# Kernel optimization log

Hardware: AMD Instinct MI355X
Metric: run time of the kernel (lower is better)

Reference implementation:

```python
import math
import jax, jax.numpy as jnp
from jax import lax
import numpy as np

D_MODEL = 1024
BATCH = 8
SEQ = 2048
DEPTH = 2

CHUNK = 64
Q_BLOCK = 128
EPS = 1e-6

MLA_HEADS = 8
MLA_NOPE = 64
MLA_ROPE = 32
MLA_V = 64
MLA_Q_RANK = 256
MLA_KV_RANK = 128
MLA_WIDTH = MLA_HEADS * MLA_V
MLA_QK_DIM = MLA_NOPE + MLA_ROPE
ROPE_THETA = 10000.0

FOX_HEADS = 8
FOX_HEAD_DIM = 64
FOX_WIDTH = FOX_HEADS * FOX_HEAD_DIM

S5_WIDTH = 512
S5_GROUP = 16
S5_GROUPS = S5_WIDTH // S5_GROUP
S5_STATE = 64
DT_MIN = 1e-3
DT_MAX = 1e-1

BRANCH_WIDTH = MLA_WIDTH + FOX_WIDTH + S5_WIDTH
IN_SPLITS = (MLA_Q_RANK, MLA_KV_RANK, MLA_ROPE,
             FOX_WIDTH, FOX_WIDTH, FOX_WIDTH, FOX_HEADS,
             S5_WIDTH,
             MLA_WIDTH, FOX_WIDTH, S5_WIDTH,
             D_MODEL, D_MODEL, D_MODEL)
IN_WIDTH = MLA_Q_RANK + MLA_KV_RANK + MLA_ROPE + 3 * FOX_WIDTH + FOX_HEADS + S5_WIDTH + BRANCH_WIDTH + 3 * D_MODEL


def rmsnorm(x, g):
    xf = x.astype(jnp.float32)
    y = xf * lax.rsqrt(jnp.mean(xf * xf, axis=-1, keepdims=True) + EPS)
    return (y * g.astype(jnp.float32)).astype(x.dtype)


def rope_tables(positions, dtype):
    inv = 1.0 / (ROPE_THETA ** (jnp.arange(0, MLA_ROPE, 2, dtype=jnp.float32) / MLA_ROPE))
    ang = positions.astype(jnp.float32)[..., None] * inv
    return jnp.cos(ang).astype(dtype)[:, :, None, :], jnp.sin(ang).astype(dtype)[:, :, None, :]


def apply_rope(x, cos, sin):
    x1, x2 = jnp.split(x, 2, axis=-1)
    return jnp.concatenate([x1 * cos - x2 * sin, x1 * sin + x2 * cos], axis=-1)


def swept_attention(q, k, v, scale, chunk_causal, cum_logf=None):
    S = q.shape[1]
    outs = []
    for i in range(S // Q_BLOCK):
        q0, q1 = i * Q_BLOCK, (i + 1) * Q_BLOCK
        kv_end = q1
        logits = jnp.einsum('bqhd,bkhd->bhqk', q[:, q0:q1], k[:, :kv_end]).astype(jnp.float32) * scale
        qpos = jnp.arange(q0, q1)[:, None]
        kpos = jnp.arange(kv_end)[None, :]
        if chunk_causal:
            allowed = (kpos // CHUNK) <= (qpos // CHUNK)
        else:
            allowed = kpos <= qpos
        if cum_logf is not None:
            c_q = jnp.transpose(cum_logf[:, q0:q1], (0, 2, 1))[..., :, None]
            c_k = jnp.transpose(cum_logf[:, :kv_end], (0, 2, 1))[..., None, :]
            logits = logits + (c_q - c_k)
        logits = jnp.where(allowed, logits, -jnp.inf)
        p = jax.nn.softmax(logits, axis=-1).astype(v.dtype)
        outs.append(jnp.einsum('bhqk,bkhd->bqhd', p, v[:, :kv_end]))
    return jnp.concatenate(outs, axis=1)


def mla_branch(cq, ckv, kpe, cos, sin, q_a_norm, w_q_up, kv_a_norm, w_kv_up, q_norm, k_norm):
    Bsz, S, _ = cq.shape
    q = (rmsnorm(cq, q_a_norm) @ w_q_up).reshape(Bsz, S, MLA_HEADS, MLA_QK_DIM)
    q_nope, q_pe = jnp.split(q, [MLA_NOPE], axis=-1)
    kv = (rmsnorm(ckv, kv_a_norm) @ w_kv_up).reshape(Bsz, S, MLA_HEADS, MLA_NOPE + MLA_V)
    k_nope, v = jnp.split(kv, [MLA_NOPE], axis=-1)
    k_pe = apply_rope(kpe[:, :, None, :], cos, sin)
    q = jnp.concatenate([q_nope, apply_rope(q_pe, cos, sin)], axis=-1)
    k = jnp.concatenate([k_nope, jnp.broadcast_to(k_pe, (Bsz, S, MLA_HEADS, MLA_ROPE))], axis=-1)
    q = rmsnorm(q, q_norm)
    k = rmsnorm(k, k_norm)
    y = swept_attention(q, k, v, 1.0 / math.sqrt(MLA_QK_DIM), chunk_causal=True)
    return y.reshape(Bsz, S, MLA_WIDTH)


def fox_branch(fq, fk, fv, ff, b_f, q_norm, k_norm):
    Bsz, S, _ = fq.shape
    q = rmsnorm(fq.reshape(Bsz, S, FOX_HEADS, FOX_HEAD_DIM), q_norm)
    k = rmsnorm(fk.reshape(Bsz, S, FOX_HEADS, FOX_HEAD_DIM), k_norm)
    v = fv.reshape(Bsz, S, FOX_HEADS, FOX_HEAD_DIM)
    log_f = jax.nn.log_sigmoid(ff.astype(jnp.float32) + b_f.astype(jnp.float32))
    cum = jnp.cumsum(log_f, axis=1)
    y = swept_attention(q, k, v, 1.0 / math.sqrt(FOX_HEAD_DIM), chunk_causal=False, cum_logf=cum)
    return y.reshape(Bsz, S, FOX_WIDTH)


def _ssm_combine(e1, e2):
    a1r, a1i, b1r, b1i = e1
    a2r, a2i, b2r, b2i = e2
    return (a2r * a1r - a2i * a1i,
            a2r * a1i + a2i * a1r,
            a2r * b1r - a2i * b1i + b2r,
            a2r * b1i + a2i * b1r + b2i)


def s5_branch(u, lam_re, lam_im, log_dt, b_re, b_im, c_re, c_im, d_skip, w_glu, b_glu):
    Bsz, S, _ = u.shape
    uf = u.astype(jnp.float32).reshape(Bsz, S, S5_GROUPS, S5_GROUP)
    dt = jnp.exp(log_dt.astype(jnp.float32))[:, None]
    lr = lam_re.astype(jnp.float32)
    li = lam_im.astype(jnp.float32)
    mag = jnp.exp(lr * dt)
    a_re = mag * jnp.cos(li * dt)
    a_im = mag * jnp.sin(li * dt)
    den = lr * lr + li * li
    f_re = ((a_re - 1.0) * lr + a_im * li) / den
    f_im = (a_im * lr - (a_re - 1.0) * li) / den
    br = b_re.astype(jnp.float32)
    bi = b_im.astype(jnp.float32)
    bb_re = f_re[..., None] * br - f_im[..., None] * bi
    bb_im = f_re[..., None] * bi + f_im[..., None] * br
    bu_re = jnp.einsum('bsgc,gnc->bsgn', uf, bb_re)
    bu_im = jnp.einsum('bsgc,gnc->bsgn', uf, bb_im)
    a_re_full = jnp.broadcast_to(a_re, bu_re.shape)
    a_im_full = jnp.broadcast_to(a_im, bu_re.shape)
    _, _, x_re, x_im = lax.associative_scan(_ssm_combine, (a_re_full, a_im_full, bu_re, bu_im), axis=1)
    y = (jnp.einsum('bsgn,gcn->bsgc', x_re, c_re.astype(jnp.float32))
         - jnp.einsum('bsgn,gcn->bsgc', x_im, c_im.astype(jnp.float32)))
    y = (y + d_skip.astype(jnp.float32).reshape(S5_GROUPS, S5_GROUP) * uf).reshape(Bsz, S, S5_WIDTH)
    z = jax.nn.gelu(y)
    z = z * jax.nn.sigmoid(z @ w_glu.astype(jnp.float32) + b_glu.astype(jnp.float32))
    return z.astype(u.dtype)


def hybrid_layer(x, cos, sin, norm_g, w_in,
                 mla_q_a_norm, mla_w_q_up, mla_kv_a_norm, mla_w_kv_up, mla_q_norm, mla_k_norm,
                 fox_b_f, fox_q_norm, fox_k_norm,
                 s5_lambda_re, s5_lambda_im, s5_log_dt, s5_b_re, s5_b_im, s5_c_re, s5_c_im,
                 s5_d, s5_w_glu, s5_b_glu, w_branch_out, w_out):
    h = rmsnorm(x, norm_g)
    proj = h @ w_in
    offsets = np.cumsum(IN_SPLITS)[:-1].tolist()
    (cq, ckv, kpe, fq, fk, fv, ff, s5u,
     g_mla, g_fox, g_s5, m_mla, m_fox, m_s5) = jnp.split(proj, offsets, axis=-1)

    y_mla = mla_branch(cq, ckv, kpe, cos, sin, mla_q_a_norm, mla_w_q_up,
                       mla_kv_a_norm, mla_w_kv_up, mla_q_norm, mla_k_norm)
    y_fox = fox_branch(fq, fk, fv, ff, fox_b_f, fox_q_norm, fox_k_norm)
    y_s5 = s5_branch(s5u, s5_lambda_re, s5_lambda_im, s5_log_dt, s5_b_re, s5_b_im,
                     s5_c_re, s5_c_im, s5_d, s5_w_glu, s5_b_glu)

    wo_mla, wo_fox, wo_s5 = jnp.split(w_branch_out, [MLA_WIDTH, MLA_WIDTH + FOX_WIDTH], axis=0)
    o_mla = (y_mla * jax.nn.silu(g_mla)) @ wo_mla
    o_fox = (y_fox * jax.nn.silu(g_fox)) @ wo_fox
    o_s5 = (y_s5 * jax.nn.silu(g_s5)) @ wo_s5
    merged = jax.nn.sigmoid(m_mla) * o_mla + jax.nn.sigmoid(m_fox) * o_fox + jax.nn.sigmoid(m_s5) * o_s5
    return x + merged @ w_out


def setup_inputs(seed: int = 0) -> dict:
    key = jax.random.key(seed)
    ks = jax.random.split(key, 32)
    f32 = jnp.float32

    def nrm(k, shape, scale):
        return jax.random.normal(k, shape, f32) * scale

    def gain(k, shape):
        return 1.0 + 0.02 * jax.random.normal(k, shape, f32)

    L = DEPTH
    x = jax.random.normal(ks[0], (BATCH, SEQ, D_MODEL), f32)
    start = jax.random.randint(ks[1], (BATCH, 1), 0, 4096, dtype=jnp.int32)
    positions = start + jnp.arange(SEQ, dtype=jnp.int32)[None, :]
    n_idx = jnp.arange(S5_STATE, dtype=f32)
    log_dt = jax.random.uniform(ks[17], (L, S5_GROUPS), f32, math.log(DT_MIN), math.log(DT_MAX))
    return {
        "x": x,
        "positions": positions,
        "norm_g": gain(ks[2], (L, D_MODEL)),
        "w_in": nrm(ks[3], (L, D_MODEL, IN_WIDTH), D_MODEL ** -0.5),
        "mla_q_a_norm": gain(ks[4], (L, MLA_Q_RANK)),
        "mla_w_q_up": nrm(ks[5], (L, MLA_Q_RANK, MLA_HEADS * MLA_QK_DIM), MLA_Q_RANK ** -0.5),
        "mla_kv_a_norm": gain(ks[6], (L, MLA_KV_RANK)),
        "mla_w_kv_up": nrm(ks[7], (L, MLA_KV_RANK, MLA_HEADS * (MLA_NOPE + MLA_V)), MLA_KV_RANK ** -0.5),
        "mla_q_norm": gain(ks[8], (L, MLA_QK_DIM)),
        "mla_k_norm": gain(ks[9], (L, MLA_QK_DIM)),
        "fox_b_f": 1.0 + 0.5 * jax.random.normal(ks[10], (L, FOX_HEADS), f32),
        "fox_q_norm": gain(ks[11], (L, FOX_HEAD_DIM)),
        "fox_k_norm": gain(ks[12], (L, FOX_HEAD_DIM)),
        "s5_lambda_re": -0.5 * (1.0 + 0.02 * jax.random.normal(ks[13], (L, S5_GROUPS, S5_STATE), f32)),
        "s5_lambda_im": math.pi * n_idx + 0.01 * jax.random.normal(ks[14], (L, S5_GROUPS, S5_STATE), f32),
        "s5_log_dt": log_dt,
        "s5_b_re": nrm(ks[15], (L, S5_GROUPS, S5_STATE, S5_GROUP), (2.0 * S5_GROUP) ** -0.5),
        "s5_b_im": nrm(ks[16], (L, S5_GROUPS, S5_STATE, S5_GROUP), (2.0 * S5_GROUP) ** -0.5),
        "s5_c_re": nrm(ks[18], (L, S5_GROUPS, S5_GROUP, S5_STATE), (2.0 * S5_STATE) ** -0.5),
        "s5_c_im": nrm(ks[19], (L, S5_GROUPS, S5_GROUP, S5_STATE), (2.0 * S5_STATE) ** -0.5),
        "s5_d": nrm(ks[20], (L, S5_WIDTH), 1.0),
        "s5_w_glu": nrm(ks[21], (L, S5_WIDTH, S5_WIDTH), S5_WIDTH ** -0.5),
        "s5_b_glu": nrm(ks[22], (L, S5_WIDTH), 0.02),
        "w_branch_out": nrm(ks[23], (L, BRANCH_WIDTH, D_MODEL), MLA_WIDTH ** -0.5),
        "w_out": nrm(ks[24], (L, D_MODEL, D_MODEL), D_MODEL ** -0.5),
    }


def reference(x, positions, norm_g, w_in,
              mla_q_a_norm, mla_w_q_up, mla_kv_a_norm, mla_w_kv_up, mla_q_norm, mla_k_norm,
              fox_b_f, fox_q_norm, fox_k_norm,
              s5_lambda_re, s5_lambda_im, s5_log_dt, s5_b_re, s5_b_im, s5_c_re, s5_c_im,
              s5_d, s5_w_glu, s5_b_glu, w_branch_out, w_out):
    cos, sin = rope_tables(positions, x.dtype)
    h = x
    for l in range(DEPTH):
        h = hybrid_layer(h, cos, sin, norm_g[l], w_in[l],
                         mla_q_a_norm[l], mla_w_q_up[l], mla_kv_a_norm[l], mla_w_kv_up[l],
                         mla_q_norm[l], mla_k_norm[l],
                         fox_b_f[l], fox_q_norm[l], fox_k_norm[l],
                         s5_lambda_re[l], s5_lambda_im[l], s5_log_dt[l], s5_b_re[l], s5_b_im[l],
                         s5_c_re[l], s5_c_im[l], s5_d[l], s5_w_glu[l], s5_b_glu[l],
                         w_branch_out[l], w_out[l])
    return h
```

## Files before the change

kernel.hip:

```cpp
#include <hip/hip_runtime.h>
#include <hip/hip_cooperative_groups.h>
#include <cstdint>
#include <cstdio>
namespace cg = cooperative_groups;

#ifndef MK_LAUNCHES
#define MK_LAUNCHES 1
#endif
#ifndef USE_XCD_BAR
#define USE_XCD_BAR 1
#endif

#define LAS __attribute__((address_space(3)))
typedef unsigned short bf16_t;
typedef short bf16x8 __attribute__((ext_vector_type(8)));
typedef short s16x4 __attribute__((ext_vector_type(4)));
typedef float f32x2 __attribute__((ext_vector_type(2)));
typedef float f32x4 __attribute__((ext_vector_type(4)));
typedef float f32x16 __attribute__((ext_vector_type(16)));
typedef unsigned u32x2 __attribute__((ext_vector_type(2)));
typedef unsigned u32x4 __attribute__((ext_vector_type(4)));

constexpr int T_ = 16384, S_ = 2048, NB_ = 8, DM = 1024, NL = 2;
constexpr int NPROJ = 2560;
// ... 127 lines not shown
            PG8_WAIT_V(8); PG8_WAIT_L(0); PG8_BAR; PG8_MMA(1, 0, At, B0); PG8_MMA(1, 1, At, B1); PG8_BAR; PG8_SCHED;
            PG8_LDB(B0, 1, 0); PG8_LDB(B1, 1, 1); PG8_SCHED; PG8_LDA(At, 1, 0); PG8_STAGE(PG8_SA(0, 1), a2 + hstepA, voffA);
            PG8_WAIT_V(8); PG8_WAIT_L(0); PG8_BAR; PG8_MMA(0, 0, At, B0); PG8_MMA(0, 1, At, B1); PG8_BAR; PG8_SCHED;
            PG8_LDA(At, 1, 1); PG8_STAGE(PG8_SB(1, 0), b3, voffB); PG8_STAGE(PG8_SB(1, 1), b3 + hstepB, voffB); PG8_STAGE(PG8_SA(1, 0), a3, voffA);
            PG8_WAIT_V(8); PG8_WAIT_L(0); PG8_BAR; PG8_MMA(1, 0, At, B0); PG8_MMA(1, 1, At, B1); PG8_BAR; PG8_SCHED;
        }
        if (wr == 0) PG8_BAR;
        const bool keep = E(acc, cur, wr, wc, fr, fq);
        if (!has_next) break;
        if (!keep) {
#pragma unroll
            for (int a = 0; a < 2; ++a)
#pragma unroll
                for (int b = 0; b < 2; ++b)
#pragma unroll
                    for (int m = 0; m < 4; ++m)
#pragma unroll
                        for (int n = 0; n < 2; ++n) acc[a][b][m][n] = (f32x4){0.f, 0.f, 0.f, 0.f};
        }
        cur = nxt; cA = nA; cB = nB; ++ui;
        if (wr == 1) PG8_BAR;
    }
    PG8_WAIT_V(0);
    PG8_BAR;
#undef PG8_SA
#undef PG8_SB
#undef PG8_STAGE
#undef PG8_LDA
#undef PG8_LDB
#undef PG8_MMA
#undef PG8_WAIT_V
#undef PG8_WAIT_L
#undef PG8_BAR
#undef PG8_SCHED
}
}

struct Args {
    const float* in[25];
    float* out;
    unsigned char* ws;
    int ph_lo, ph_hi, probe, pad;
};
enum { I_X = 0, I_POS, I_NORMG, I_WIN, I_QAN, I_WQUP, I_KVAN, I_WKVUP, I_MQN, I_MKN, I_FBF, I_FQN, I_FKN,
       I_LRE, I_LIM, I_LDT, I_BRE, I_BIM, I_CRE, I_CIM, I_S5D, I_WGLU, I_BGLU, I_WBO, I_WOUT };

typedef const __attribute__((address_space(4))) Args* ArgsP;
__device__ __forceinline__ ArgsP get_args() { ArgsP p = (ArgsP)__builtin_amdgcn_kernarg_segment_ptr(); asm volatile("" : "+s"(p)); return p; }
__device__ __forceinline__ int grid_g() { int g = (int)gridDim.x; asm volatile("" : "+s"(g)); return g; }
struct Ctx {
    LAS unsigned char* lds;
    char* ldsg;
    int G, bid;
};
#define PHASE_IDS() int tid = threadIdx.x; asm volatile("" : "+v"(tid)); const int lane = tid & 63, wave = __builtin_amdgcn_readfirstlane(tid >> 6); (void)lane; (void)wave

using pg8::Unit;
using pg8::tile_at;

__device__ __forceinline__ float rstd_of(const float* ss, int row) { return rsqrtf(ss[row] * (1.f / DM) + EPS); }

struct SchedIn {
    const char* XG; const char* WIN; int mode, G, c;
    __device__ __forceinline__ bool next(int i, Unit& u) const {
        int pm, pn; if (!tile_at((long)(i >> 1) * G + c, 64, mode ? 2 : 8, pm, pn)) return false;
        pn = mode ? pn + 6 : (pn >= 6 ? pn + 2 : pn);
        const int h = i & 1;
        u.A = XG + ((size_t)h * T_ + (size_t)pm * 256) * 512 * 2;
        u.B = WIN + ((size_t)h * NIN + (size_t)pn * 256) * 512 * 2;
        u.pm = pm; u.pn = pn; u.kind = h; return true;
    }
};
struct EpiProj {
    static constexpr bool PERM = true;
    bf16_t* P; const float* ss; float* ff32; float* ssq;
    __device__ __forceinline__ bool operator()(f32x4 (&acc)[2][2][4][2], const Unit& u, int wr, int wc, int fr, int fq) const {
        if (u.kind == 0) return true;
        const int row0 = u.pm * 256 + wr * 64 + fr, col0 = u.pn * 256 + wc * 32 + 8 * fq;
        float rs[2][4];
#pragma unroll
        for (int ai = 0; ai < 2; ++ai)
#pragma unroll
            for (int m = 0; m < 4; ++m) rs[ai][m] = ss[row0 + ai * 128 + m * 16];
#pragma unroll
        for (int ai = 0; ai < 2; ++ai)
#pragma unroll
            for (int m = 0; m < 4; ++m) { const int row = row0 + ai * 128 + m * 16; const float r_ = rsqrtf(rs[ai][m] * (1.f / DM) + EPS); bf16_t* rp = P + (size_t)row * NPROJ + col0;
#pragma unroll
                for (int bj = 0; bj < 2; ++bj) { const f32x4 v0 = acc[ai][bj][m][0] * r_, v1 = acc[ai][bj][m][1] * r_;
                    u32x4 w; w.x = pk_bf16(v0[0], v0[1]); w.y = pk_bf16(v0[2], v0[3]); w.z = pk_bf16(v1[0], v1[1]); w.w = pk_bf16(v1[2], v1[3]);
                    *(u32x4*)(rp + bj * 128) = w;
                    if (u.pn == 1 && bj == 1 && wc == 1 && fq == 0) { float* f = ff32 + (size_t)row * 8; *(f32x4*)f = v0; *(f32x4*)(f + 4) = v1; } }
                if (u.pn < 2) {
                    const f32x4 a0 = acc[ai][0][m][0] * r_, a1 = acc[ai][0][m][1] * r_; float sq = (a0[0] * a0[0] + a0[1] * a0[1]) + (a0[2] * a0[2] + a0[3] * a0[3]) + (a1[0] * a1[0] + a1[1] * a1[1]) + (a1[2] * a1[2] + a1[3] * a1[3]);
                    if (u.pn == 0) { const f32x4 b0 = acc[ai][1][m][0] * r_, b1 = acc[ai][1][m][1] * r_; sq += (b0[0] * b0[0] + b0[1] * b0[1]) + (b0[2] * b0[2] + b0[3] * b0[3]) + (b1[0] * b1[0] + b1[1] * b1[1]) + (b1[2] * b1[2] + b1[3] * b1[3]); }
                    sq += __shfl_xor(sq, 16); sq += __shfl_xor(sq, 32);
                    if (fq == 0) atomicAdd(ssq + (u.pn == 0 ? 0 : NL * T_) + row, sq); } }
        return false;
    }
};

struct SchedUp { const char* P; const char* WQ; const char* WKV; int G, c;
    __device__ __forceinline__ bool next(int i, Unit& u) const {
        long L = (long)i * G + c; int pm, pn;
        if (G == 256) { if (c < 128 || i >= 4) return false; L = (long)i * 128 + (c - 128); }
        if (L < 256) { tile_at(L, 64, 4, pm, pn); u.A = P + (size_t)pm * 256 * NPROJ * 2 + 256 * 2; u.B = WKV + (size_t)pn * 256 * 256 * 2; u.kind = 1; }
// ... 458 lines not shown
    const int n_items = part == 0 ? N_A : N_B;
    if (gw < n_items) {
        ConvD dc = conv_desc(item_of(gw)); float xc[32]; conv_load(dc, lane, xc);
        for (int it = gw; it < n_items; it += ngw) {
            const int nit = it + ngw; const bool hn = nit < n_items;
            ConvD dn = dc; float xn[32];
#pragma unroll
            for (int i = 0; i < 32; ++i) xn[i] = 0.f;
            if (hn) { dn = conv_desc(item_of(nit)); conv_load(dn, lane, xn); }
            SBAR();
            conv_finish(dc, scr, lane, xc);
            dc = dn;
#pragma unroll
            for (int i = 0; i < 32; ++i) xc[i] = xn[i];
        }
    }
    if (part == 1) {
    for (long it = (wave == 1 ? (long)c.bid * 64 + lane : (long)NL * 32 * 64); it < NL * 32 * 64; it += (long)grid_g() * 64) {
        const int n = (int)(it & 63), g = (int)((it >> 6) & 31), l = (int)(it >> 11);
        const float dt = expf(ap->in[I_LDT][l * 32 + g]);
        const float lr = ap->in[I_LRE][(l * 32 + g) * 64 + n], li = ap->in[I_LIM][(l * 32 + g) * 64 + n];
        const float mag = expf(lr * dt), ang = li * dt;
        float rev = ang * 0.15915494309189535f; rev -= floorf(rev);
        const float are = mag * __builtin_amdgcn_cosf(rev), aim = mag * __builtin_amdgcn_sinf(rev);
        float pr = are, pi = aim;
#pragma unroll
        for (int s = 0; s < 6; ++s) { const float nr = pr * pr - pi * pi, ni = 2.f * pr * pi; pr = nr; pi = ni; }
        ((f32x4*)(ws + WS_TA))[it] = (f32x4){are, aim, pr, pi};
        const float den = lr * lr + li * li;
        const float fre = ((are - 1.f) * lr + aim * li) / den, fim = (aim * lr - (are - 1.f) * li) / den;
        const float* bre = ap->in[I_BRE] + it * 16; const float* bim = ap->in[I_BIM] + it * 16;
        float bbr[16], bbi[16];
#pragma unroll
        for (int cc = 0; cc < 16; ++cc) { const float br = bre[cc], bi = bim[cc]; bbr[cc] = fre * br - fim * bi; bbi[cc] = fre * bi + fim * br; }
        { const int nre = (n < 32) ? n : 64 + (n - 32), nim = nre + 32; bf16_t* tb = (bf16_t*)(ws + WS_TBB) + (size_t)(l * 32 + g) * 128 * 16;
          u32x4 w0, w1;
          w0.x = pk_bf16(bbr[0], bbr[1]); w0.y = pk_bf16(bbr[2], bbr[3]); w0.z = pk_bf16(bbr[4], bbr[5]); w0.w = pk_bf16(bbr[6], bbr[7]);
          w1.x = pk_bf16(bbr[8], bbr[9]); w1.y = pk_bf16(bbr[10], bbr[11]); w1.z = pk_bf16(bbr[12], bbr[13]); w1.w = pk_bf16(bbr[14], bbr[15]);
          *(u32x4*)(tb + nre * 16) = w0; *(u32x4*)(tb + nre * 16 + 8) = w1;
          w0.x = pk_bf16(bbi[0], bbi[1]); w0.y = pk_bf16(bbi[2], bbi[3]); w0.z = pk_bf16(bbi[4], bbi[5]); w0.w = pk_bf16(bbi[6], bbi[7]);
          w1.x = pk_bf16(bbi[8], bbi[9]); w1.y = pk_bf16(bbi[10], bbi[11]); w1.z = pk_bf16(bbi[12], bbi[13]); w1.w = pk_bf16(bbi[14], bbi[15]);
          *(u32x4*)(tb + nim * 16) = w0; *(u32x4*)(tb + nim * 16 + 8) = w1; }
        { bf16_t* tc = (bf16_t*)(ws + WS_TC) + (size_t)(l * 32 + g) * 16 * 128;
#pragma unroll
          for (int cc = 0; cc < 16; ++cc) { const float cr = ap->in[I_CRE][((size_t)(l * 32 + g) * 16 + cc) * 64 + n], ci = ap->in[I_CIM][((size_t)(l * 32 + g) * 16 + cc) * 64 + n];
              *(unsigned*)(tc + cc * 128 + 2 * n) = pk_bf16(cr, -ci); } }
    }
    }
    if (part == 0) { const float* x = ap->in[I_X]; const float* g0 = ap->in[I_NORMG]; bf16_t* XG = (bf16_t*)(ws + WS_XG); float* ss = (float*)(ws + WS_SS);
      f32x4 gv[4];
#pragma unroll
      for (int j = 0; j < 4; ++j) gv[j] = *(const f32x4*)(g0 + j * 256 + lane * 4);
      f32x4 nxv[4];
#pragma unroll
      for (int j = 0; j < 4; ++j) nxv[j] = *(const f32x4*)(x + (size_t)(gw < T_ ? gw : 0) * DM + j * 256 + lane * 4);
      for (int row = gw; row < T_; row += ngw) { float s = 0.f; f32x4 v[4];
#pragma unroll
          for (int j = 0; j < 4; ++j) v[j] = nxv[j];
          { const int nrow = (row + ngw < T_) ? row + ngw : row;
#pragma unroll
            for (int j = 0; j < 4; ++j) nxv[j] = *(const f32x4*)(x + (size_t)nrow * DM + j * 256 + lane * 4); }
          SBAR();
#pragma unroll
          for (int j = 0; j < 4; ++j) { const int col = j * 256 + lane * 4; const f32x4 g = gv[j];
              s += (v[j][0] * v[j][0] + v[j][1] * v[j][1]) + (v[j][2] * v[j][2] + v[j][3] * v[j][3]);
              u32x2 w; w.x = pk_bf16(v[j][0] * g[0], v[j][1] * g[1]); w.y = pk_bf16(v[j][2] * g[2], v[j][3] * g[3]);
              *(u32x2*)(XG + ((size_t)(col >> 9) * T_ + row) * 512 + (col & 511)) = w; }
          s = wave_sum(s); if (lane == 0) ss[row] = s; }
      for (long i = gtid; i < T_; i += gthreads) ss[T_ + i] = 0.f;
      for (long i = gtid; i < 2 * NL * T_; i += gthreads) ((float*)(ws + WS_SSQ))[i] = 0.f;
      for (long i = gtid; i < (long)NL * 1024 * 16; i += gthreads) *(u32x4*)((bf16_t*)(ws + WS_WKV) + (i >> 4) * 256 + 128 + (i & 15) * 8) = (u32x4){0u, 0u, 0u, 0u}; }
}

struct S5Coef { float a1r, a1i, a2r, a2i, a3r, a3i, a4r, a4i; };
__device__ __forceinline__ S5Coef s5_coef(float ar, float ai) { S5Coef q; q.a1r = ar; q.a1i = ai; q.a2r = ar * ar - ai * ai; q.a2i = 2.f * ar * ai; q.a3r = q.a2r * ar - q.a2i * ai; q.a3i = q.a2r * ai + q.a2i * ar; q.a4r = q.a2r * q.a2r - q.a2i * q.a2i; q.a4i = 2.f * q.a2r * q.a2i; return q; }
__device__ __forceinline__ float other_half(float v, int hi) { auto rr = __builtin_amdgcn_permlane32_swap(__float_as_uint(v), __float_as_uint(v), false, false); return __uint_as_float(hi ? rr[0] : rr[1]); }
template <bool NEEDX>
__device__ __forceinline__ void s5_scan32(f32x16& xr, f32x16& xi, const S5Coef& q, float& sr, float& si, int hi) {
    float er[4], ei[4];
#pragma unroll
    for (int k = 0; k < 4; ++k) {
        const float r0 = xr[4 * k], i0 = xi[4 * k];
        const float r1 = q.a1r * r0 - q.a1i * i0 + xr[4 * k + 1], i1 = q.a1r * i0 + q.a1i * r0 + xi[4 * k + 1];
        const float r2 = q.a1r * r1 - q.a1i * i1 + xr[4 * k + 2], i2 = q.a1r * i1 + q.a1i * r1 + xi[4 * k + 2];
        const float r3 = q.a1r * r2 - q.a1i * i2 + xr[4 * k + 3], i3 = q.a1r * i2 + q.a1i * r2 + xi[4 * k + 3];
        if (NEEDX) { xr[4 * k + 1] = r1; xi[4 * k + 1] = i1; xr[4 * k + 2] = r2; xi[4 * k + 2] = i2; xr[4 * k + 3] = r3; xi[4 * k + 3] = i3; }
        er[k] = r3; ei[k] = i3;
    }
    float pr[4], pi[4];
#pragma unroll
    for (int k = 0; k < 4; ++k) {
        const float orr = other_half(er[k], hi), oii = other_half(ei[k], hi);
        const float e0r = hi ? orr : er[k], e0i = hi ? oii : ei[k], e1r = hi ? er[k] : orr, e1i = hi ? ei[k] : oii;
        const float p0r = sr, p0i = si;
        float nr = q.a4r * sr - q.a4i * si + e0r, ni = q.a4r * si + q.a4i * sr + e0i; sr = nr; si = ni;
        const float p1r = sr, p1i = si;
        nr = q.a4r * sr - q.a4i * si + e1r; ni = q.a4r * si + q.a4i * sr + e1i; sr = nr; si = ni;
        pr[k] = hi ? p1r : p0r; pi[k] = hi ? p1i : p0i;
    }
    if (NEEDX) {
#pragma unroll
        for (int k = 0; k < 4; ++k) {
            xr[4 * k + 0] += q.a1r * pr[k] - q.a1i * pi[k]; xi[4 * k + 0] += q.a1r * pi[k] + q.a1i * pr[k];
            xr[4 * k + 1] += q.a2r * pr[k] - q.a2i * pi[k]; xi[4 * k + 1] += q.a2r * pi[k] + q.a2i * pr[k];
            xr[4 * k + 2] += q.a3r * pr[k] - q.a3i * pi[k]; xi[4 * k + 2] += q.a3r * pi[k] + q.a3i * pr[k];
            xr[4 * k + 3] += q.a4r * pr[k] - q.a4i * pi[k]; xi[4 * k + 3] += q.a4r * pi[k] + q.a4i * pr[k];
        }
    }
}
constexpr int S5_XPITCH = 272, S5_XWAVE = 32 * S5_XPITCH;
template <bool FULL>
__device__ __forceinline__ void s5_pass(const Ctx& c, int l, bool dry) {
    PHASE_IDS(); ArgsP ap = get_args(); unsigned char* ws = ap->ws; bf16_t* P = (bf16_t*)(ws + WS_PROJ); const float* dsk = ap->in[I_S5D] + l * 512;
    const int cl = lane & 31, hi = lane >> 5;
    char* Xl = c.ldsg + wave * S5_XWAVE;
    const int gw = c.bid * 8 + wave, ngw = grid_g() * 8;
    for (int task = gw; task < NB_ * 32 * 8; task += ngw) {
        const int g = task & 31, q8 = (task >> 5) & 7, b = task >> 8;
        const int tb0 = (l * 32 + g) * 64;
        const f32x4 taA = ((const f32x4*)(ws + WS_TA))[tb0 + cl], taB = ((const f32x4*)(ws + WS_TA))[tb0 + 32 + cl];
        const S5Coef qA = s5_coef(taA[0], taA[1]), qB = s5_coef(taB[0], taB[1]);
        bf16x8 bbf[4];
        { const bf16_t* tbb = (const bf16_t*)(ws + WS_TBB) + (size_t)(l * 32 + g) * 128 * 16;
#pragma unroll
          for (int blk = 0; blk < 4; ++blk) bbf[blk] = *(const bf16x8*)(tbb + (blk * 32 + cl) * 16 + 8 * hi); }
        float sAr = 0.f, sAi = 0.f, sBr = 0.f, sBi = 0.f;
        bf16x8 cm[4];
        if (FULL) {
            const bf16_t* tcm = (const bf16_t*)(ws + WS_TC) + (size_t)(l * 32 + g) * 16 * 128;
#pragma unroll
            for (int ks = 0; ks < 4; ++ks) cm[ks] = *(const bf16x8*)(tcm + (lane & 15) * 128 + ks * 32 + 8 * (lane >> 4));
            const f32x2* Ep = (const f32x2*)(ws + WS_E) + ((size_t)(b * 32) * 32 + g) * 64;
            const int nprev = 4 * q8;
            for (int j0 = 0; j0 < nprev; j0 += 8) {
                f32x2 eA[8], eB[8];
#pragma unroll
                for (int i = 0; i < 8; ++i) { const int cp = (j0 + i < nprev) ? j0 + i : 0; eA[i] = Ep[(size_t)cp * 2048 + cl]; eB[i] = Ep[(size_t)cp * 2048 + 32 + cl]; }
#pragma unroll
                for (int i = 0; i < 8; ++i) if (j0 + i < nprev) {
                    float nr = taA[2] * sAr - taA[3] * sAi + eA[i][0], ni = taA[2] * sAi + taA[3] * sAr + eA[i][1]; sAr = nr; sAi = ni;
                    nr = taB[2] * sBr - taB[3] * sBi + eB[i][0]; ni = taB[2] * sBi + taB[3] * sBr + eB[i][1]; sBr = nr; sBi = ni; }
            }
        }
        const f32x4 dv = *(const f32x4*)(dsk + 16 * g + 4 * (lane >> 4));
        const size_t ubase = (size_t)(b * S_ + 4 * q8 * 64 + cl) * NPROJ + 2048 + 16 * g + 8 * hi;
        bf16x8 ua_n = *(const bf16x8*)(P + ubase);
        const size_t uebase = (size_t)(b * S_ + 4 * q8 * 64 + (lane & 15)) * NPROJ + 2048 + 16 * g + 4 * (lane >> 4);
        for (int i8 = 0; i8 < 8; ++i8) {
            const bf16x8 ua = ua_n;
            if (i8 < 7) ua_n = *(const bf16x8*)(P + ubase + (size_t)(i8 + 1) * 32 * NPROJ);
            u32x2 ue0 = (u32x2){0u, 0u}, ue1 = (u32x2){0u, 0u};
            if (FULL) { ue0 = *(const u32x2*)(P + uebase + (size_t)i8 * 32 * NPROJ); ue1 = *(const u32x2*)(P + uebase + (size_t)(i8 * 32 + 16) * NPROJ); }
            const int ch = 4 * q8 + (i8 >> 1), rb = i8 & 1, tok0 = b * S_ + ch * 64;
            if (!FULL && rb == 0) { sAr = 0.f; sAi = 0.f; sBr = 0.f; sBi = 0.f; }
            f32x16 bu0 = __builtin_amdgcn_mfma_f32_32x32x16_bf16(ua, bbf[0], f32x16{}, 0, 0, 0);
            f32x16 bu1 = __builtin_amdgcn_mfma_f32_32x32x16_bf16(ua, bbf[1], f32x16{}, 0, 0, 0);
            f32x16 bu2 = __builtin_amdgcn_mfma_f32_32x32x16_bf16(ua, bbf[2], f32x16{}, 0, 0, 0);
            f32x16 bu3 = __builtin_amdgcn_mfma_f32_32x32x16_bf16(ua, bbf[3], f32x16{}, 0, 0, 0);
            s5_scan32<FULL>(bu0, bu1, qA, sAr, sAi, hi);
            s5_scan32<FULL>(bu2, bu3, qB, sBr, sBi, hi);
            if (FULL) {
#pragma unroll
                for (int r = 0; r < 16; ++r) { const int t = (r & 3) + 8 * (r >> 2) + 4 * hi;
                    *(unsigned*)(Xl + t * S5_XPITCH + 4 * cl) = pk_bf16(bu0[r], bu1[r]);
                    *(unsigned*)(Xl + t * S5_XPITCH + 128 + 4 * cl) = pk_bf16(bu2[r], bu3[r]); }
                asm volatile("s_waitcnt lgkmcnt(0)" ::: "memory");
#pragma unroll
                for (int tb = 0; tb < 2; ++tb) {
                    f32x4 y = (f32x4){0.f, 0.f, 0.f, 0.f};
#pragma unroll
                    for (int ks = 0; ks < 4; ++ks) { const bf16x8 xb = *(const bf16x8*)(Xl + (16 * tb + (lane & 15)) * S5_XPITCH + (ks * 32 + 8 * (lane >> 4)) * 2);
                        y = __builtin_amdgcn_mfma_f32_16x16x32_bf16(cm[ks], xb, y, 0, 0, 0); }
                    const int q4 = lane >> 4;
                    const size_t tokz = (size_t)(tok0 + rb * 32 + tb * 16 + (lane & 15));
                    bf16_t* zp = (bf16_t*)(ws + WS_Z) + tokz * 512 + 16 * g + 4 * q4;
                    const u32x2 uu = tb ? ue1 : ue0;
                    const float y0 = y[0] + dv[0] * bf_lo(uu.x), y1 = y[1] + dv[1] * bf_hi(uu.x), y2 = y[2] + dv[2] * bf_lo(uu.y), y3 = y[3] + dv[3] * bf_hi(uu.y);
                    u32x2 w; w.x = pk_bf16(gelu_tanh(y0), gelu_tanh(y1)); w.y = pk_bf16(gelu_tanh(y2), gelu_tanh(y3));
                    if (!dry) *(u32x2*)zp = w;
                }
                asm volatile("s_waitcnt lgkmcnt(0)" ::: "memory");
            }
            if (!FULL && rb == 1) { if (hi == 0) { f32x2* Eo = (f32x2*)(ws + WS_E) + (size_t)((b * 32 + ch) * 32 + g) * 64; Eo[cl] = (f32x2){sAr, sAi}; Eo[32 + cl] = (f32x2){sBr, sBi}; } }
        }
    }
}

__device__ __forceinline__ void unpack8(const u32x4 w, float (&v)[8]) { v[0] = bf_lo(w.x); v[1] = bf_hi(w.x); v[2] = bf_lo(w.y); v[3] = bf_hi(w.y); v[4] = bf_lo(w.z); v[5] = bf_hi(w.z); v[6] = bf_lo(w.w); v[7] = bf_hi(w.w); }
__device__ __forceinline__ u32x4 pack8(const float (&v)[8]) { u32x4 w; w.x = pk_bf16(v[0], v[1]); w.y = pk_bf16(v[2], v[3]); w.z = pk_bf16(v[4], v[5]); w.w = pk_bf16(v[6], v[7]); return w; }
__device__ __forceinline__ void prep_phase(const Ctx& c, int l, bool dry) {
    PHASE_IDS(); ArgsP ap = get_args(); unsigned char* ws = ap->ws;

    bf16_t* P = (bf16_t*)(ws + WS_PROJ); bf16_t* QUP = (bf16_t*)(ws + WS_QUP); bf16_t* KVUP = (bf16_t*)(ws + WS_KVUP); bf16_t* KM = (bf16_t*)(ws + WS_KM);
    if (wave == 0) for (int bh = c.bid; bh < 64; bh += grid_g()) {
        const int b = bh >> 3, h = bh & 7; const float bf = ap->in[I_FBF][l * 8 + h];
        const float* ff = (const float*)(ws + WS_FF32) + (size_t)(b * S_) * 8 + h; float* cum = (float*)(ws + WS_CUM) + (size_t)bh * S_;
        float xv[32];
#pragma unroll
        for (int it = 0; it < 32; ++it) xv[it] = ff[(size_t)(it * 64 + lane) * 8];
        float carry = 0.f;
#pragma unroll
        for (int it = 0; it < 32; ++it) { const float xx = xv[it] + bf;
            float v = fminf(xx, 0.f) - log1pf(__expf(-fabsf(xx)));
            v += __builtin_bit_cast(float, __builtin_amdgcn_update_dpp(0, __builtin_bit_cast(int, v), 0x111, 0xF, 0xF, false));
            v += __builtin_bit_cast(float, __builtin_amdgcn_update_dpp(0, __builtin_bit_cast(int, v), 0x112, 0xF, 0xF, false));
            v += __builtin_bit_cast(float, __builtin_amdgcn_update_dpp(0, __builtin_bit_cast(int, v), 0x114, 0xF, 0xF, false));
            v += __builtin_bit_cast(float, __builtin_amdgcn_update_dpp(0, __builtin_bit_cast(int, v), 0x118, 0xF, 0xF, false));
            const int iv = __builtin_bit_cast(int, v);
            const float t0 = __builtin_bit_cast(float, __builtin_amdgcn_readlane(iv, 15)), t1 = __builtin_bit_cast(float, __builtin_amdgcn_readlane(iv, 31));
            const float t2 = __builtin_bit_cast(float, __builtin_amdgcn_readlane(iv, 47)), t3 = __builtin_bit_cast(float, __builtin_amdgcn_readlane(iv, 63));
            const int rw = lane >> 4;
            v += carry + (rw == 1 ? t0 : rw == 2 ? t0 + t1 : rw == 3 ? (t0 + t1) + t2 : 0.f);
            if (!dry) cum[it * 64 + lane] = v * LOG2E;
            carry += ((t0 + t1) + t2) + t3; }
    }
    const float* qn = ap->in[I_MQN] + l * 96; const float* kn = ap->in[I_MKN] + l * 96; const float* fqn = ap->in[I_FQN] + l * 64; const float* fkn = ap->in[I_FKN] + l * 64;
    const int* pos = (const int*)ap->in[I_POS];
    const int hd = lane >> 3, j = lane & 7;
    const float QSC = 0.10206207261596575f * LOG2E, FSC = 0.125f * LOG2E;
    const int gw = c.bid * 8 + wave, ngw = grid_g() * 8;
    float gq[12], gk[12], gfq[8], gfk[8];
#pragma unroll
    for (int e = 0; e < 8; ++e) { gq[e] = qn[8 * j + e]; gk[e] = kn[8 * j + e]; gfq[e] = fqn[8 * j + e]; gfk[e] = fkn[8 * j + e]; }
    gq[8] = qn[64 + 2 * j]; gq[9] = qn[65 + 2 * j]; gq[10] = qn[80 + 2 * j]; gq[11] = qn[81 + 2 * j];
    gk[8] = kn[64 + 2 * j]; gk[9] = kn[65 + 2 * j]; gk[10] = kn[80 + 2 * j]; gk[11] = kn[81 + 2 * j];
    struct PrepIn { float pf; u32x4 q; unsigned q1, q2; u32x4 k; unsigned p1, p2; u32x4 fq, fk; };
    auto prep_load = [&](int row) -> PrepIn { PrepIn r_;
        const bf16_t* pr = P + (size_t)row * NPROJ; const bf16_t* qp = QUP + (size_t)row * 768 + 96 * hd; const bf16_t* kp = KM + (size_t)row * 768 + 96 * hd;
        r_.pf = (float)pos[row];
        r_.q = *(const u32x4*)(qp + 8 * j); r_.q1 = *(const unsigned*)(qp + 64 + 2 * j); r_.q2 = *(const unsigned*)(qp + 80 + 2 * j);
        r_.k = *(const u32x4*)(kp + 8 * j);
        r_.p1 = *(const unsigned*)(pr + 384 + 2 * j); r_.p2 = *(const unsigned*)(pr + 400 + 2 * j);
        r_.fq = *(const u32x4*)(pr + 512 + 64 * hd + 8 * j); r_.fk = *(const u32x4*)(pr + 1024 + 64 * hd + 8 * j); return r_; };
    PrepIn nx_ = prep_load(gw < T_ ? gw : 0);
    for (int row = gw; row < T_; row += ngw) {
        bf16_t* pr = P + (size_t)row * NPROJ;
        bf16_t* qp = QUP + (size_t)row * 768 + 96 * hd; bf16_t* ko = KM + (size_t)row * 768 + 96 * hd;
        bf16_t* fqp = pr + 512 + 64 * hd + 8 * j; bf16_t* fkp = pr + 1024 + 64 * hd + 8 * j;
        const PrepIn in_ = nx_;
        { const int nrow = row + ngw; nx_ = prep_load(nrow < T_ ? nrow : row); }
        SBAR();
        const float pf = in_.pf;
        const u32x4 l_q = in_.q; const unsigned l_q1 = in_.q1, l_q2 = in_.q2;
        const u32x4 l_k = in_.k; const unsigned l_p1 = in_.p1, l_p2 = in_.p2;
        const u32x4 l_fq = in_.fq, l_fk = in_.fk;
        float cs[2], sn[2];
#pragma unroll
        for (int e = 0; e < 2; ++e) { const int i = 2 * j + e; const float inv = exp2f(-(float)i * (13.287712379549449f / 16.f)); const float ang = pf * inv;
            float rev = ang * 0.15915494309189535f; rev -= floorf(rev); cs[e] = __builtin_amdgcn_cosf(rev); sn[e] = __builtin_amdgcn_sinf(rev); }
        u32x4 o_q, o_k, o_fq, o_fk; unsigned o_q1, o_q2, o_k1, o_k2;
        { float v[8]; unpack8(l_q, v);
          const float x1[2] = {bf_lo(l_q1), bf_hi(l_q1)}, x2[2] = {bf_lo(l_q2), bf_hi(l_q2)};
          float ssq = 0.f;
#pragma unroll
          for (int e = 0; e < 8; ++e) ssq += v[e] * v[e];
          float r1[2], r2[2];
#pragma unroll
          for (int e = 0; e < 2; ++e) { r1[e] = x1[e] * cs[e] - x2[e] * sn[e]; r2[e] = x1[e] * sn[e] + x2[e] * cs[e]; ssq += r1[e] * r1[e] + r2[e] * r2[e]; }
          const float rn = rsqrtf(sum8(ssq) * (1.f / 96) + EPS) * QSC;
#pragma unroll
          for (int e = 0; e < 8; ++e) v[e] *= rn * gq[e];
          o_q = pack8(v);
          o_q1 = pk_bf16(r1[0] * rn * gq[8], r1[1] * rn * gq[9]);
          o_q2 = pk_bf16(r2[0] * rn * gq[10], r2[1] * rn * gq[11]); }
        { float v[8]; unpack8(l_k, v);
          const float x1[2] = {bf_lo(l_p1), bf_hi(l_p1)}, x2[2] = {bf_lo(l_p2), bf_hi(l_p2)};
          float ssq = 0.f;
#pragma unroll
          for (int e = 0; e < 8; ++e) ssq += v[e] * v[e];
          float r1[2], r2[2];
#pragma unroll
          for (int e = 0; e < 2; ++e) { r1[e] = x1[e] * cs[e] - x2[e] * sn[e]; r2[e] = x1[e] * sn[e] + x2[e] * cs[e]; ssq += r1[e] * r1[e] + r2[e] * r2[e]; }
          const float rn = rsqrtf(sum8(ssq) * (1.f / 96) + EPS);
#pragma unroll
          for (int e = 0; e < 8; ++e) v[e] *= rn * gk[e];
          o_k = pack8(v);
          o_k1 = pk_bf16(r1[0] * rn * gk[8], r1[1] * rn * gk[9]);
          o_k2 = pk_bf16(r2[0] * rn * gk[10], r2[1] * rn * gk[11]); }
        { float v[8]; unpack8(l_fq, v); float ssq = 0.f;
#pragma unroll
          for (int e = 0; e < 8; ++e) ssq += v[e] * v[e];
          const float rn = rsqrtf(sum8(ssq) * (1.f / 64) + EPS) * FSC;
#pragma unroll
          for (int e = 0; e < 8; ++e) v[e] *= rn * gfq[e];
          o_fq = pack8(v); }
        { float v[8]; unpack8(l_fk, v); float ssq = 0.f;
#pragma unroll
          for (int e = 0; e < 8; ++e) ssq += v[e] * v[e];
          const float rn = rsqrtf(sum8(ssq) * (1.f / 64) + EPS);
#pragma unroll
          for (int e = 0; e < 8; ++e) v[e] *= rn * gfk[e];
          o_fk = pack8(v); }
        if (!dry) {
            *(u32x4*)(qp + 8 * j) = o_q; *(unsigned*)(qp + 64 + 2 * j) = o_q1; *(unsigned*)(qp + 80 + 2 * j) = o_q2;
            *(u32x4*)(ko + 8 * j) = o_k; *(unsigned*)(ko + 64 + 2 * j) = o_k1; *(unsigned*)(ko + 80 + 2 * j) = o_k2;
            *(u32x4*)fqp = o_fq; *(u32x4*)fkp = o_fk;
        }
    }
}

__device__ __forceinline__ void attn_phase(const Ctx& c, int l, bool dry) {
    PHASE_IDS(); ArgsP ap = get_args(); unsigned char* ws = ap->ws;
    bf16_t* P = (bf16_t*)(ws + WS_PROJ); bf16_t* QUP = (bf16_t*)(ws + WS_QUP); const bf16_t* KVUP = (const bf16_t*)(ws + WS_KVUP); const bf16_t* KM = (const bf16_t*)(ws + WS_KM);
    const float* CUM = (const float*)(ws + WS_CUM);
    float sbound;
    { float mq = fabsf(ap->in[I_FQN][l * 64 + lane]), mk = fabsf(ap->in[I_FKN][l * 64 + lane]);
#pragma unroll
      for (int o = 1; o < 64; o <<= 1) { mq = fmaxf(mq, __shfl_xor(mq, o)); mk = fmaxf(mk, __shfl_xor(mk, o)); }
      sbound = 2.f * 1.05f * 8.f * LOG2E * mq * mk; }
    for (int L = c.bid; L < 256; L += grid_g()) {
        const int bh = L & 63, p = L >> 6, b = bh >> 3, h = bh & 7; const size_t r0 = (size_t)b * S_;
        const float* cum = CUM + (size_t)bh * S_;
        int T0f[2];
#pragma unroll
        for (int e = 0; e < 2; ++e) { const int q0 = (2 * p + e) * 256, nb = q0 >> 6; const float c0 = cum[q0]; bool need = false;
            if (lane < nb) need = (sbound + c0 - cum[64 * lane + 63] >= -40.f);
            const unsigned long long bal = __ballot(need);
            T0f[e] = __builtin_amdgcn_readfirstlane((bal ? (__ffsll((long long)bal) - 1) : nb) & ~1); }
#pragma unroll 1
        for (int e = 0; e < 2; ++e)
            attn::attn_unit<96, false>(QUP + r0 * 768 + 96 * h, 768, KM + r0 * 768 + 96 * h, 768, KVUP + r0 * 512 + 64 * h, 512, nullptr, (e ? p : 7 - p) * 256, c.ldsg, dry, 0.f, 0);
#pragma unroll 1
        for (int e = 0; e < 2; ++e)
            attn::attn_unit<64, true>(P + r0 * NPROJ + 512 + 64 * h, NPROJ, P + r0 * NPROJ + 1024 + 64 * h, NPROJ, P + r0 * NPROJ + 1536 + 64 * h, NPROJ, cum, (2 * p + e) * 256, c.ldsg, dry, sbound, e ? T0f[1] : T0f[0]);
    }
}

#if USE_XCD_BAR
#define XB_TMO      128
#define XB_XCNT(j)  (256  + 64 * (j))
#define XB_XSUB(j)  (1280 + 64 * (j))
#define XB_XGEN(j)  (2304 + 64 * (j))
#define XB_TOP      3328
#define XB_TOPGEN   3392
#define XCD_BAR_WORDS 3456
#define XB_SPIN_CAP (1u << 22)
__device__ __forceinline__ unsigned xb_ld(unsigned* p)              { return __hip_atomic_load(p, __ATOMIC_RELAXED, __HIP_MEMORY_SCOPE_AGENT); }
__device__ __forceinline__ unsigned xb_add(unsigned* p, unsigned v) { return __hip_atomic_fetch_add(p, v, __ATOMIC_RELAXED, __HIP_MEMORY_SCOPE_AGENT); }
__device__ __forceinline__ unsigned xb_xcc_id() { return (unsigned)__builtin_amdgcn_s_getreg((3 << 11) | 20) & 0xFu; }
#define XB_SPIN(cond, bar) do { unsigned _sp = 0; while (cond) { __builtin_amdgcn_s_sleep(1); \
    if ((++_sp & 255u) == 0u) { if (xb_ld(&(bar)[XB_TMO])) break; if (_sp > XB_SPIN_CAP) { atomicAdd(&(bar)[XB_TMO], 1u); break; } } } } while (0)
struct XcdBarrier { unsigned* bar; unsigned x; volatile LAS unsigned* st; };
__device__ __forceinline__ XcdBarrier xcd_barrier_post(unsigned* bar, volatile LAS unsigned* st) {
    XcdBarrier b; b.bar = bar; b.x = xb_xcc_id(); b.st = st;
    if (threadIdx.x == 0) (void)xb_add(&bar[XB_XCNT(b.x)], 1u);
    return b;
}
__device__ __forceinline__ void xcd_barrier_complete(unsigned* bar, unsigned x, unsigned& nloc, unsigned& nx) {
    const unsigned G = gridDim.x * gridDim.y * gridDim.z;
    unsigned sum, cnt, mine, sp = 0u;
    for (;;) {
        sum = 0u; cnt = 0u; mine = 0u;
#pragma unroll
        for (unsigned j = 0; j < 16; ++j) { const unsigned c = xb_ld(&bar[XB_XCNT(j)]); sum += c; cnt += (c > 0u) ? 1u : 0u; mine = (j == x) ? c : mine; }
        if (sum == G) break;
        __builtin_amdgcn_s_sleep(1);
        if ((++sp & 255u) == 0u) { if (xb_ld(&bar[XB_TMO])) break; if (sp > XB_SPIN_CAP) { atomicAdd(&bar[XB_TMO], 1u); break; } }
    }
    nloc = mine > 0u ? mine : 1u; nx = cnt > 0u ? cnt : 1u;
}
__device__ __forceinline__ void xcd_barrier(const XcdBarrier& b) {
    asm volatile("s_waitcnt vmcnt(0)" ::: "memory");
    __syncthreads();
    if (threadIdx.x == 0) {
// ... 15 lines not shown
            asm volatile("s_waitcnt vmcnt(0)" ::: "memory");
        } else {
            XB_SPIN(xb_ld(&bar[XB_XGEN(b.x)]) == gen, bar);
            __builtin_amdgcn_fence(__ATOMIC_ACQUIRE, "agent");
            asm volatile("s_waitcnt vmcnt(0)" ::: "memory");
        }
    }
    __syncthreads();
}
#endif

constexpr int LDS_MAIN = 131072, LDS_BYTES = LDS_MAIN + 1024;
static_assert(attn::LDS_BYTES <= LDS_MAIN && 8 * S5_XWAVE <= LDS_MAIN && 8 * 8448 <= LDS_MAIN, "LDS map");

__device__ __forceinline__ void ph_inproj(const Ctx& c, int l) {
    ArgsP ap = get_args(); unsigned char* ws = ap->ws;
    SchedIn S{(const char*)(ws + WS_XG), (const char*)(ws + WS_WIN) + (size_t)l * 2 * NIN * 512 * 2, 0, grid_g(), c.bid};
    EpiProj E{(bf16_t*)(ws + WS_PROJ), (const float*)(ws + WS_SS) + (size_t)l * T_, (float*)(ws + WS_FF32), (float*)(ws + WS_SSQ) + (size_t)l * T_};
    pg8::gemm_phase(c.lds, 512, 512, 8, S, E);
}
__device__ __forceinline__ void ph_fv(const Ctx& c, int l) {
    ArgsP ap = get_args(); unsigned char* ws = ap->ws;
    SchedIn S{(const char*)(ws + WS_XG), (const char*)(ws + WS_WIN) + (size_t)l * 2 * NIN * 512 * 2, 1, grid_g(), c.bid};
    EpiProj E{(bf16_t*)(ws + WS_PROJ), (const float*)(ws + WS_SS) + (size_t)l * T_, (float*)(ws + WS_FF32), (float*)(ws + WS_SSQ) + (size_t)l * T_};
    pg8::gemm_phase(c.lds, 512, 512, 8, S, E);
}
__device__ __forceinline__ void ph_up(const Ctx& c, int l) {
    ArgsP ap = get_args(); unsigned char* ws = ap->ws;
    SchedUp S{(const char*)(ws + WS_PROJ), (const char*)(ws + WS_WQ) + (size_t)l * 768 * 256 * 2, (const char*)(ws + WS_WKV) + (size_t)l * 1024 * 256 * 2, grid_g(), c.bid};
    EpiUp E{(bf16_t*)(ws + WS_QUP), (bf16_t*)(ws + WS_KM), (bf16_t*)(ws + WS_KVUP), (const float*)(ws + WS_SSQ) + (size_t)l * T_}; pg8::gemm_phase(c.lds, NPROJ, 256, 4, S, E);
}
__device__ __forceinline__ void ph_gate(const Ctx& c, int l) {
    ArgsP ap = get_args(); unsigned char* ws = ap->ws;
    SchedGate S{(const char*)ws, l, grid_g(), c.bid};
    EpiGate E{ws, ap->in[I_BGLU] + l * 512, l};
    pg8::gemm_phase(c.lds, 512, 512, 8, S, E);
}
__device__ __forceinline__ void ph_merge(const Ctx& c, int l) {
    ArgsP ap = get_args(); unsigned char* ws = ap->ws;
    SchedMerge S{(const char*)ws, l, grid_g(), c.bid};
    EpiMerge E{ws, l, c.bid >> 1};
    pg8::gemm_phase(c.lds, 512, 512, 8, S, E);
}
__device__ __forceinline__ void ph_out(const Ctx& c, int l, bool dry) {
    ArgsP ap = get_args(); unsigned char* ws = ap->ws;
    SchedPlain S{(const char*)(ws + WS_PROJ) + (size_t)T_ * 1024 * 2, (size_t)256 * 1024 * 2, (const char*)(ws + WS_WOUT) + (size_t)l * DM * DM * 2, (size_t)256 * 1024 * 2, 4, grid_g(), c.bid};
    const bool lastl = (l == NL - 1);
    EpiOut E{l == 0 ? ap->in[I_X] : (const float*)ap->out, ap->out, lastl ? nullptr : (bf16_t*)(ws + WS_XG), lastl ? nullptr : ap->in[I_NORMG] + (l + 1) * DM, lastl ? nullptr : (float*)(ws + WS_SS) + (size_t)(l + 1) * T_, dry};
    pg8::gemm_phase(c.lds, 1024, 1024, 16, S, E);
}

__global__ void __launch_bounds__(512, 2) trunk_fwd(Args args) {
    extern __shared__ __attribute__((aligned(16))) unsigned char lds[];
    Ctx c; c.lds = (LAS unsigned char*)lds; c.ldsg = (char*)lds; c.G = gridDim.x; c.bid = blockIdx.x;
#if MK_LAUNCHES == 1
#if USE_XCD_BAR
    if (threadIdx.x < 4) ((volatile LAS unsigned*)(c.lds + LDS_MAIN))[threadIdx.x] = 0u;
    __syncthreads();
    XcdBarrier bar = xcd_barrier_post((unsigned*)(args.ws + WS_CTL) + 4096, (volatile LAS unsigned*)(c.lds + LDS_MAIN));
#define GRID_BAR() xcd_barrier(bar)
#else
    cg::grid_group grid = cg::this_grid();
#define GRID_BAR() grid.sync()
#endif
#else
#define GRID_BAR() do {} while (0)
#endif
    const int lo = args.ph_lo, hi = args.ph_hi;
#ifndef PH_MASK
#define PH_MASK 0xfff
#endif
#define IN(k) (lo <= (k) && (k) < hi)
#define PHM(j) ((PH_MASK >> (j)) & 1)
#define SEAM(k) do { if (IN(k) && IN((k) + 1)) GRID_BAR(); } while (0)

#ifndef ENABLE_PROBES
#define ENABLE_PROBES 0
#endif
#if ENABLE_PROBES
    const int probe = args.probe;
#define REP(j) for (int rep = (probe == (j)) ? 0 : 1; rep < 2; ++rep)
#else
#define REP(j) for (int rep = 1; rep < 2; ++rep)
#endif
    if (PHM(0) && IN(0)) { REP(1) phase0(c, 0); } SEAM(0);
    for (int l = 0; l < NL; ++l) {
        const int pb = 1 + 7 * l;
        if (PHM(1) && IN(pb + 0)) {
            if (l == 0 && (c.bid & 1)) { phase0(c, 1); __syncthreads(); }
            REP(2) ph_inproj(c, l);
            if (l == 0 && !(c.bid & 1)) phase0(c, 1); }
        SEAM(pb + 0);
        if (IN(pb + 1)) {
            if (c.bid & 1) { if (PHM(9)) REP(5) s5_pass<false>(c, l, false); if (PHM(2)) REP(4) ph_fv(c, l); if (PHM(2)) REP(3) ph_up(c, l); }
            else { if (PHM(2)) REP(4) ph_fv(c, l); if (PHM(2)) REP(3) ph_up(c, l); if (PHM(9)) REP(5) s5_pass<false>(c, l, false); } }
        SEAM(pb + 1);
        if (IN(pb + 2)) {
            if (c.bid & 1) { if (PHM(10)) REP(7) s5_pass<true>(c, l, rep == 0); if (PHM(3)) REP(6) prep_phase(c, l, rep == 0); }
            else { if (PHM(3)) REP(6) prep_phase(c, l, rep == 0); if (PHM(10)) REP(7) s5_pass<true>(c, l, rep == 0); } }
        SEAM(pb + 2);
        if (IN(pb + 3)) { if (PHM(4)) REP(8) attn_phase(c, l, rep == 0); }
        SEAM(pb + 3);
        if (PHM(5) && IN(pb + 4)) REP(10) ph_gate(c, l);
        SEAM(pb + 4);
        if (PHM(6) && IN(pb + 5)) REP(11) ph_merge(c, l);
        SEAM(pb + 5);
        if (PHM(7) && IN(pb + 6)) REP(12) ph_out(c, l, rep == 0);
// ... 43 lines not shown
```

Baseline: 1.259 ms.

## Remap block IDs to XCD-aware virtual blocks for locality in non-GEMM phases

Adds a virtual block index that permutes the 256 workgroups so consecutive virtual blocks land on the same XCD, given round-robin XCD dispatch. The rmsnorm and prep phases switch from grid-strided rows to contiguous 8-row chunks per wave. The S5, cumsum and attention phases remap work so tasks sharing the same batch/head data run on one XCD and reuse its L2. This is meant to cut cross-XCD L2 misses and strided access, but it hardcodes a 256-block grid and may unbalance work.

```diff
diff --git a/kernel.hip b/kernel.hip
--- a/kernel.hip
+++ b/kernel.hip
@@ -203,6 +203,7 @@
     LAS unsigned char* lds;
     char* ldsg;
     int G, bid;
+    int vb;
 };
 #define PHASE_IDS() int tid = threadIdx.x; asm volatile("" : "+v"(tid)); const int lane = tid & 63, wave = __builtin_amdgcn_readfirstlane(tid >> 6); (void)lane; (void)wave
 
@@ -767,12 +768,13 @@
 #pragma unroll
       for (int j = 0; j < 4; ++j) gv[j] = *(const f32x4*)(g0 + j * 256 + lane * 4);
       f32x4 nxv[4];
-#pragma unroll
-      for (int j = 0; j < 4; ++j) nxv[j] = *(const f32x4*)(x + (size_t)(gw < T_ ? gw : 0) * DM + j * 256 + lane * 4);
-      for (int row = gw; row < T_; row += ngw) { float s = 0.f; f32x4 v[4];
+      const int gwv = c.vb * 8 + wave; const bool g256 = grid_g() == 256; const int row_b = g256 ? gwv * 8 : gw, row_s = g256 ? 1 : ngw, row_e = g256 ? gwv * 8 + 8 : T_;
+#pragma unroll
+      for (int j = 0; j < 4; ++j) nxv[j] = *(const f32x4*)(x + (size_t)(row_b < T_ ? row_b : 0) * DM + j * 256 + lane * 4);
+      for (int row = row_b; row < row_e; row += row_s) { float s = 0.f; f32x4 v[4];
 #pragma unroll
           for (int j = 0; j < 4; ++j) v[j] = nxv[j];
-          { const int nrow = (row + ngw < T_) ? row + ngw : row;
+          { const int nrow = (row + row_s < row_e) ? row + row_s : row;
 #pragma unroll
             for (int j = 0; j < 4; ++j) nxv[j] = *(const f32x4*)(x + (size_t)nrow * DM + j * 256 + lane * 4); }
           SBAR();
@@ -829,7 +831,7 @@
     PHASE_IDS(); ArgsP ap = get_args(); unsigned char* ws = ap->ws; bf16_t* P = (bf16_t*)(ws + WS_PROJ); const float* dsk = ap->in[I_S5D] + l * 512;
     const int cl = lane & 31, hi = lane >> 5;
     char* Xl = c.ldsg + wave * S5_XWAVE;
-    const int gw = c.bid * 8 + wave, ngw = grid_g() * 8;
+    const int gw = c.vb * 8 + wave, ngw = grid_g() * 8;
     for (int task = gw; task < NB_ * 32 * 8; task += ngw) {
         const int g = task & 31, q8 = (task >> 5) & 7, b = task >> 8;
         const int tb0 = (l * 32 + g) * 64;
@@ -907,8 +909,8 @@
     PHASE_IDS(); ArgsP ap = get_args(); unsigned char* ws = ap->ws;
 
     bf16_t* P = (bf16_t*)(ws + WS_PROJ); bf16_t* QUP = (bf16_t*)(ws + WS_QUP); bf16_t* KVUP = (bf16_t*)(ws + WS_KVUP); bf16_t* KM = (bf16_t*)(ws + WS_KM);
-    if (wave == 0) for (int bh = c.bid; bh < 64; bh += grid_g()) {
-        const int b = bh >> 3, h = bh & 7; const float bf = ap->in[I_FBF][l * 8 + h];
+    if (wave == 0) for (int bq = (grid_g() == 256) ? ((c.bid >> 3) < 8 ? (c.bid & 7) * 8 + (c.bid >> 3) : 64) : c.bid; bq < 64; bq += grid_g()) {
+        const int bh = bq, b = bh >> 3, h = bh & 7; const float bf = ap->in[I_FBF][l * 8 + h];
         const float* ff = (const float*)(ws + WS_FF32) + (size_t)(b * S_) * 8 + h; float* cum = (float*)(ws + WS_CUM) + (size_t)bh * S_;
         float xv[32];
 #pragma unroll
@@ -933,7 +935,9 @@
     const int* pos = (const int*)ap->in[I_POS];
     const int hd = lane >> 3, j = lane & 7;
     const float QSC = 0.10206207261596575f * LOG2E, FSC = 0.125f * LOG2E;
-    const int gw = c.bid * 8 + wave, ngw = grid_g() * 8;
+    const int gw = c.vb * 8 + wave, ngw = grid_g() * 8;
+    const bool g256 = grid_g() == 256;
+    const int row_b = g256 ? gw * 8 : gw, row_s = g256 ? 1 : ngw, row_e = g256 ? gw * 8 + 8 : T_;
     float gq[12], gk[12], gfq[8], gfk[8];
 #pragma unroll
     for (int e = 0; e < 8; ++e) { gq[e] = qn[8 * j + e]; gk[e] = kn[8 * j + e]; gfq[e] = fqn[8 * j + e]; gfk[e] = fkn[8 * j + e]; }
@@ -947,13 +951,13 @@
         r_.k = *(const u32x4*)(kp + 8 * j);
         r_.p1 = *(const unsigned*)(pr + 384 + 2 * j); r_.p2 = *(const unsigned*)(pr + 400 + 2 * j);
         r_.fq = *(const u32x4*)(pr + 512 + 64 * hd + 8 * j); r_.fk = *(const u32x4*)(pr + 1024 + 64 * hd + 8 * j); return r_; };
-    PrepIn nx_ = prep_load(gw < T_ ? gw : 0);
-    for (int row = gw; row < T_; row += ngw) {
+    PrepIn nx_ = prep_load(row_b < T_ ? row_b : 0);
+    for (int row = row_b; row < row_e; row += row_s) {
         bf16_t* pr = P + (size_t)row * NPROJ;
         bf16_t* qp = QUP + (size_t)row * 768 + 96 * hd; bf16_t* ko = KM + (size_t)row * 768 + 96 * hd;
         bf16_t* fqp = pr + 512 + 64 * hd + 8 * j; bf16_t* fkp = pr + 1024 + 64 * hd + 8 * j;
         const PrepIn in_ = nx_;
-        { const int nrow = row + ngw; nx_ = prep_load(nrow < T_ ? nrow : row); }
+        { const int nrow = row + row_s; nx_ = prep_load(nrow < row_e ? nrow : row); }
         SBAR();
         const float pf = in_.pf;
         const u32x4 l_q = in_.q; const unsigned l_q1 = in_.q1, l_q2 = in_.q2;
@@ -1023,8 +1027,8 @@
 #pragma unroll
       for (int o = 1; o < 64; o <<= 1) { mq = fmaxf(mq, __shfl_xor(mq, o)); mk = fmaxf(mk, __shfl_xor(mk, o)); }
       sbound = 2.f * 1.05f * 8.f * LOG2E * mq * mk; }
-    for (int L = c.bid; L < 256; L += grid_g()) {
-        const int bh = L & 63, p = L >> 6, b = bh >> 3, h = bh & 7; const size_t r0 = (size_t)b * S_;
+    for (int L = c.vb; L < 256; L += grid_g()) {
+        const int bh = (L >> 5) * 8 + (L & 7), p = (L >> 3) & 3, b = bh >> 3, h = bh & 7; const size_t r0 = (size_t)b * S_;
         const float* cum = CUM + (size_t)bh * S_;
         int T0f[2];
 #pragma unroll
@@ -1146,7 +1150,7 @@
 
 __global__ void __launch_bounds__(512, 2) trunk_fwd(Args args) {
     extern __shared__ __attribute__((aligned(16))) unsigned char lds[];
-    Ctx c; c.lds = (LAS unsigned char*)lds; c.ldsg = (char*)lds; c.G = gridDim.x; c.bid = blockIdx.x;
+    Ctx c; c.lds = (LAS unsigned char*)lds; c.ldsg = (char*)lds; c.G = gridDim.x; c.bid = blockIdx.x; c.vb = (gridDim.x == 256) ? (int)((blockIdx.x & 7) * 32 + (blockIdx.x >> 3)) : (int)blockIdx.x;
 #if MK_LAUNCHES == 1
 #if USE_XCD_BAR
     if (threadIdx.x < 4) ((volatile LAS unsigned*)(c.lds + LDS_MAIN))[threadIdx.x] = 0u;
```

Result: no change. 1.253 ms (-0.5%).
